# Optimization experiments

Hardware: AMD Instinct MI355X
Metric: run time of the kernel (lower is better)

The kernel has to match this reference:

```python
"""Hybrid parallel-branch decoder trunk (2 layers).

Each layer:  x += W_out( sum_n sigmoid(G_n h) * (y_n P_n) ),  h = RMSNorm(x)
  with four causal token mixers y_n run in parallel on the same h, all fed by
  ONE combined input projection of h whose columns are partitioned among
  (A) chunked gMLP spatial gating, (B) DSA-style indexer-selected sparse attention,
  (C) chunkwise-parallel mLSTM, (D) gated short convolution, plus the branch gates;
  then x += W_down(relu(W_up RMSNorm(x))^2).
Input  x: (BATCH, SEQ, D_MODEL) float32; per-layer parameters are stacked on a
leading DEPTH axis.  Output: (BATCH, SEQ, D_MODEL).
"""
import jax, jax.numpy as jnp
from jax import lax
import numpy as np

D_MODEL = 1024
BATCH = 4
SEQ = 4096
DEPTH = 2

N_BRANCH = 4
BRANCH_W = 256
SGU_GROUPS = 4
SGU_GD = BRANCH_W // SGU_GROUPS
SGU_CHUNK = 128
ATT_HEADS = 4
ATT_HD = 64
IDX_HEADS = 8
IDX_HD = 64
TOPK_MAX = 256
QBLOCK = 128
ROPE_THETA = 10000.0
MLSTM_HEADS = 4
MLSTM_HD = 64
MLSTM_CHUNK = 128
CONV_WIDTH = 3
D_FF = 4 * D_MODEL
EPS = 1e-6

SPLIT_SIZES = (
    BRANCH_W, BRANCH_W,
    ATT_HEADS * ATT_HD, ATT_HEADS * ATT_HD, ATT_HEADS * ATT_HD,
    IDX_HEADS * IDX_HD, IDX_HD, IDX_HEADS,
    MLSTM_HEADS * MLSTM_HD, MLSTM_HEADS * MLSTM_HD, MLSTM_HEADS * MLSTM_HD, MLSTM_HEADS * MLSTM_HD,
    MLSTM_HEADS, MLSTM_HEADS,
    BRANCH_W, BRANCH_W, BRANCH_W,
    N_BRANCH * D_MODEL,
)
IN_W = sum(SPLIT_SIZES)


def rms_norm(x, g):
    xf = x.astype(jnp.float32)
    y = xf * lax.rsqrt(jnp.mean(xf * xf, axis=-1, keepdims=True) + EPS)
    return (y * g.astype(jnp.float32)).astype(x.dtype)


def layer_norm_nobias(x, g):
    xf = x.astype(jnp.float32)
    mu = jnp.mean(xf, axis=-1, keepdims=True)
    var = jnp.mean(jnp.square(xf - mu), axis=-1, keepdims=True)
    return ((xf - mu) * lax.rsqrt(var + EPS) * g.astype(jnp.float32)).astype(x.dtype)


def rotary(x, pos):
    d = x.shape[-1]
    half = d // 2
    inv = jnp.float32(ROPE_THETA) ** (-jnp.arange(half, dtype=jnp.float32) * 2.0 / d)
    ang = pos.astype(jnp.float32)[:, None] * inv[None, :]
    cos = jnp.cos(ang)[None, :, None, :]
    sin = jnp.sin(ang)[None, :, None, :]
    xf = x.astype(jnp.float32)
    x1, x2 = xf[..., :half], xf[..., half:]
    return jnp.concatenate([x1 * cos - x2 * sin, x2 * cos + x1 * sin], axis=-1).astype(x.dtype)


def sgu_mix(u, v, norm_g, w_s, b_s):
    bn, s, w = v.shape
    v = rms_norm(v, norm_g).reshape(bn, s // SGU_CHUNK, SGU_CHUNK, SGU_GROUPS, SGU_GD)
    mask = jnp.tril(jnp.ones((SGU_CHUNK, SGU_CHUNK), dtype=w_s.dtype))
    mixed = jnp.einsum('gts,bcsgd->bctgd', w_s * mask, v) + b_s.T[:, :, None]
    return u * mixed.reshape(bn, s, w)


def dsa_attention(q, k, v, q_idx, k_idx, w_idx):
    bn, s = q.shape[:2]
    n_sel = min(TOPK_MAX, s // 4)
    nb = s // QBLOCK
    kpos = jnp.arange(s)

    def to_blocks(a):
        return jnp.moveaxis(a.reshape((bn, nb, QBLOCK) + a.shape[2:]), 1, 0)

    def one_block(args):
        blk, qb, qib, wb = args
        tpos = blk * QBLOCK + jnp.arange(QBLOCK)
        rel = jax.nn.relu(jnp.einsum('bqhd,bsd->bqhs', qib, k_idx).astype(jnp.float32) * (IDX_HD ** -0.5))
        score = jnp.einsum('bqh,bqhs->bqs', wb.astype(jnp.float32) * (IDX_HEADS ** -0.5), rel)
        causal = kpos[None, :] <= tpos[:, None]
        score = jnp.where(causal[None], score, -jnp.inf)
        _, idx = lax.top_k(score, n_sel)
        valid = idx <= tpos[None, :, None]
        ks = jax.vmap(lambda a, i: a[i])(k, idx)
        vs = jax.vmap(lambda a, i: a[i])(v, idx)
        logits = jnp.einsum('bqhd,bqkhd->bhqk', qb, ks).astype(jnp.float32) * (ATT_HD ** -0.5)
        logits = jnp.where(valid[:, None], logits, -jnp.inf)
        p = jax.nn.softmax(logits, axis=-1).astype(vs.dtype)
        return jnp.einsum('bhqk,bqkhd->bqhd', p, vs)

    out = lax.map(one_block, (jnp.arange(nb), to_blocks(q), to_blocks(q_idx), to_blocks(w_idx)))
    return jnp.moveaxis(out, 0, 1).reshape(bn, s, -1)


def mlstm_chunkwise(q, k, v, i_pre, f_pre):
    bn, s, nh, d = q.shape
    nc = s // MLSTM_CHUNK
    L = MLSTM_CHUNK

    def chunks(a):
        a = a.astype(jnp.float32).reshape((bn, nc, L) + a.shape[2:])
        return jnp.moveaxis(a, (1, 3), (0, 2))

    xs = (chunks(q), chunks(k * (d ** -0.5)), chunks(v), chunks(i_pre), chunks(f_pre))
    tril = jnp.tril(jnp.ones((L, L), dtype=bool))

    def step(carry, inp):
        c_st, n_st, m_st = carry
        qc, kc, vc, ig, fg = inp
        b = jnp.cumsum(jax.nn.log_sigmoid(fg), axis=-1)
        dmat = jnp.where(tril, b[..., :, None] - b[..., None, :] + ig[..., None, :], -jnp.inf)
        inter = b + m_st[..., None]
        mj = jnp.maximum(inter, jnp.max(dmat, axis=-1))
        a = jnp.exp(dmat - mj[..., None]) * jnp.einsum('bhjd,bhsd->bhjs', qc, kc)
        w_inter = jnp.exp(inter - mj)
        num = w_inter[..., None] * jnp.einsum('bhjd,bhde->bhje', qc, c_st) + jnp.einsum('bhjs,bhse->bhje', a, vc)
        den = w_inter * jnp.einsum('bhjd,bhd->bhj', qc, n_st) + jnp.sum(a, axis=-1)
        h = num / jnp.maximum(jnp.abs(den), jnp.exp(-mj))[..., None]
        b_last = b[..., -1]
        m_new = mj[..., -1]
        wk = jnp.exp(b_last[..., None] - b + ig - m_new[..., None])
        decay = jnp.exp(b_last + m_st - m_new)
        c_new = decay[..., None, None] * c_st + jnp.einsum('bhs,bhsd,bhse->bhde', wk, kc, vc)
        n_new = decay[..., None] * n_st + jnp.einsum('bhs,bhsd->bhd', wk, kc)
        return (c_new, n_new, m_new), h

    init = (jnp.zeros((bn, nh, d, d), jnp.float32), jnp.zeros((bn, nh, d), jnp.float32),
            jnp.zeros((bn, nh), jnp.float32))
    _, hs = lax.scan(step, init, xs)
    return jnp.moveaxis(hs, (0, 2), (1, 3)).reshape(bn, s, nh, d)


def short_conv(b_gate, c_gate, x_in, w):
    z = c_gate * x_in
    y = lax.conv_general_dilated(z, w[:, None, :], window_strides=(1,), padding=[(CONV_WIDTH - 1, 0)],
                                 dimension_numbers=('NWC', 'WIO', 'NWC'), feature_group_count=z.shape[-1])
    return b_gate * y


def hybrid_mixer(h, pos, w_in, sgu_norm, sgu_w, sgu_b, q_norm, k_norm, kidx_norm,
                 i_bias, f_bias, mlstm_norm, conv_w, w_branch, w_out):
    bn, s, _ = h.shape
    proj = h @ w_in
    offsets = np.cumsum(SPLIT_SIZES)[:-1].tolist()
    (a_u, a_v, b_q, b_k, b_v, b_qi, b_ki, b_wi, c_q, c_k, c_v, c_o, c_i, c_f,
     d_b, d_c, d_x, g) = jnp.split(proj, offsets, axis=-1)

    def heads(a, nh):
        return a.reshape(bn, s, nh, -1)

    y_a = sgu_mix(jax.nn.gelu(a_u), jax.nn.gelu(a_v), sgu_norm, sgu_w, sgu_b)
    q = rotary(rms_norm(heads(b_q, ATT_HEADS), q_norm), pos)
    k = rotary(rms_norm(heads(b_k, ATT_HEADS), k_norm), pos)
    v = heads(b_v, ATT_HEADS)
    qi = rotary(heads(b_qi, IDX_HEADS), pos)
    ki = rotary(layer_norm_nobias(b_ki, kidx_norm)[:, :, None, :], pos)[:, :, 0, :]
    y_b = dsa_attention(q, k, v, qi, ki, b_wi)
    hc = mlstm_chunkwise(heads(c_q, MLSTM_HEADS), heads(c_k, MLSTM_HEADS), heads(c_v, MLSTM_HEADS),
                         c_i + i_bias, c_f + f_bias).astype(h.dtype)
    hc = rms_norm(hc, mlstm_norm.reshape(MLSTM_HEADS, MLSTM_HD)).reshape(bn, s, -1)
    y_c = jax.nn.sigmoid(c_o) * hc
    y_d = short_conv(d_b, d_c, d_x, conv_w)
    gates = jax.nn.sigmoid(g.reshape(bn, s, N_BRANCH, D_MODEL))
    merged = gates[:, :, 0] * (y_a @ w_branch[0])
    merged = merged + gates[:, :, 1] * (y_b @ w_branch[1])
    merged = merged + gates[:, :, 2] * (y_c @ w_branch[2])
    merged = merged + gates[:, :, 3] * (y_d @ w_branch[3])
    return merged @ w_out


def squared_relu_mlp(h, w_up, w_down):
    return jnp.square(jax.nn.relu(h @ w_up)) @ w_down


def setup_inputs(seed: int = 0) -> dict:
    key = jax.random.key(seed)
    ks = jax.random.split(key, 20)
    f32 = jnp.float32

    def nrm(k, shape, scale):
        return jax.random.normal(k, shape, f32) * scale

    def gain(k, shape):
        return 1.0 + 0.02 * jax.random.normal(k, shape, f32)

    f_bias = jnp.linspace(3.0, 6.0, MLSTM_HEADS, dtype=f32)[None, :] + 0.1 * jax.random.normal(ks[11], (DEPTH, MLSTM_HEADS), f32)
    return {
        "x": nrm(ks[0], (BATCH, SEQ, D_MODEL), 1.0),
        "ln_mix": gain(ks[1], (DEPTH, D_MODEL)),
        "w_in": nrm(ks[2], (DEPTH, D_MODEL, IN_W), D_MODEL ** -0.5),
        "sgu_norm": gain(ks[3], (DEPTH, BRANCH_W)),
        "sgu_w": nrm(ks[4], (DEPTH, SGU_GROUPS, SGU_CHUNK, SGU_CHUNK), SGU_CHUNK ** -0.5),
        "sgu_b": gain(ks[5], (DEPTH, SGU_GROUPS, SGU_CHUNK)),
        "q_norm": gain(ks[6], (DEPTH, ATT_HD)),
        "k_norm": gain(ks[7], (DEPTH, ATT_HD)),
        "kidx_norm": gain(ks[8], (DEPTH, IDX_HD)),
        "mlstm_i_bias": nrm(ks[10], (DEPTH, MLSTM_HEADS), 0.1),
        "mlstm_f_bias": f_bias,
        "mlstm_norm": gain(ks[12], (DEPTH, MLSTM_HEADS * MLSTM_HD)),
        "conv_w": nrm(ks[13], (DEPTH, CONV_WIDTH, BRANCH_W), CONV_WIDTH ** -0.5),
        "w_branch": nrm(ks[14], (DEPTH, N_BRANCH, BRANCH_W, D_MODEL), BRANCH_W ** -0.5),
        "w_out": nrm(ks[15], (DEPTH, D_MODEL, D_MODEL), D_MODEL ** -0.5),
        "ln_mlp": gain(ks[16], (DEPTH, D_MODEL)),
        "w_up": nrm(ks[17], (DEPTH, D_MODEL, D_FF), D_MODEL ** -0.5),
        "w_down": nrm(ks[18], (DEPTH, D_FF, D_MODEL), D_FF ** -0.5),
    }


def reference(x, ln_mix, w_in, sgu_norm, sgu_w, sgu_b, q_norm, k_norm, kidx_norm,
              mlstm_i_bias, mlstm_f_bias, mlstm_norm, conv_w, w_branch, w_out,
              ln_mlp, w_up, w_down):
    pos = jnp.arange(x.shape[1], dtype=jnp.int32)
    for l in range(DEPTH):
        h = rms_norm(x, ln_mix[l])
        x = x + hybrid_mixer(h, pos, w_in[l], sgu_norm[l], sgu_w[l], sgu_b[l], q_norm[l], k_norm[l],
                             kidx_norm[l], mlstm_i_bias[l], mlstm_f_bias[l], mlstm_norm[l],
                             conv_w[l], w_branch[l], w_out[l])
        h = rms_norm(x, ln_mlp[l])
        x = x + squared_relu_mlp(h, w_up[l], w_down[l])
    return x
```

## Files before the change

### kernel.hip

```cpp
#define MK_MULTI 0
#include <hip/hip_runtime.h>
#include <hip/hip_cooperative_groups.h>
#include <cstdio>
#include <cstdint>
namespace cg = cooperative_groups;

#define LAS __attribute__((address_space(3)))
typedef unsigned short bf16_t;
typedef short bf16x8 __attribute__((ext_vector_type(8)));
typedef float f32x4 __attribute__((ext_vector_type(4)));
typedef float f32x2 __attribute__((ext_vector_type(2)));
typedef unsigned u32x4 __attribute__((ext_vector_type(4)));
typedef unsigned u32x2 __attribute__((ext_vector_type(2)));

constexpr int D = 1024, NB = 4, S = 4096, M = NB * S, DEPTH = 2, FF = 4096, INW = 7760;
constexpr int O_AU = 0, O_AV = 256, O_BQ = 512, O_BK = 768, O_BV = 1024, O_QI = 1280, O_KI = 1792, O_WI = 1856,
              O_CQ = 1864, O_CK = 2120, O_CV = 2376, O_CO = 2632, O_CI = 2888, O_CF = 2892, O_DB = 2896, O_DC = 3152, O_DX = 3408, O_G = 3664;
constexpr int PW = 3840;
constexpr int P_AU = 0, P_AV = 256, P_Q = 512, P_K = 768, P_V = 1024, P_QI = 1280, P_CQ = 1792, P_CK = 2048, P_CV = 2304, P_CO = 2560,
              P_DB = 2816, P_DC = 3072, P_DX = 3328, P_KI = 3584;
constexpr float EPS = 1e-6f;
constexpr int NWAVES = 8, NT = 512;

constexpr size_t MiB = 1u << 20;
// ... 208 lines not shown
                        for (int n = 0; n < 2; ++n) s += (x1[n][0] + x1[n][1]) + (x1[n][2] + x1[n][3]) + (x2[n][0] + x2[n][1]) + (x2[n][2] + x2[n][3]);
                        s += __shfl_xor(s, 16); s += __shfl_xor(s, 32); const float mu = s * (1.f / 64.f);
#pragma unroll
                        for (int n = 0; n < 2; ++n) { x1[n] = x1[n] - mu; x2[n] = x2[n] - mu; }
                    }
                    if (mode) {
                        float q = 0.f;
#pragma unroll
                        for (int n = 0; n < 2; ++n) { const f32x4 a = x1[n] * x1[n], b = x2[n] * x2[n]; q += (a[0] + a[1]) + (a[2] + a[3]) + (b[0] + b[1]) + (b[2] + b[3]); }
                        q += __shfl_xor(q, 16); q += __shfl_xor(q, 32); const float rr = rsqrtf(q * (1.f / 64.f) + EPS);
#pragma unroll
                        for (int n = 0; n < 2; ++n) { x1[n] = x1[n] * rr * g1[n]; x2[n] = x2[n] * rr * g2[n]; }
                    }
                    f32x4 o1[2], o2[2];
#pragma unroll
                    for (int n = 0; n < 2; ++n) { const f32x4 c = *(const f32x4*)(cs + (size_t)pos * 32 + 8 * fq + 4 * n), s = *(const f32x4*)(sn + (size_t)pos * 32 + 8 * fq + 4 * n);
                        o1[n] = x1[n] * c - x2[n] * s; o2[n] = x2[n] * c + x1[n] * s; }
                    bf16_t* op = P + (size_t)row * PW + 256 * T + 64 * wc + 8 * fq;
                    *(u32x4*)op = pack8(o1[0], o1[1]); *(u32x4*)(op + 32) = pack8(o2[0], o2[1]);
                    if (T == 14) { bf16_t* kp = KI + (size_t)row * 64 + 8 * fq; *(u32x4*)kp = pack8(o1[0], o1[1]); *(u32x4*)(kp + 32) = pack8(o2[0], o2[1]); }
                }
            return;
        }
        const int act = (T <= 1) ? 1 : 0; const float sc = (T == 8) ? 0.125f : 1.0f;
#pragma unroll
        for (int ai = 0; ai < 2; ++ai)
#pragma unroll
            for (int m = 0; m < 4; ++m) {
                const int row = row0 + ai * 128 + m * 16; const float rs = row_scale(ssq, row) * sc;
                bf16_t* op = P + (size_t)row * PW + 256 * T + 32 * wc + 8 * fq; float qv = 0.f;
#pragma unroll
                for (int bj = 0; bj < 2; ++bj) { f32x4 v0 = acc[ai][bj][m][0] * rs, v1 = acc[ai][bj][m][1] * rs;
                    if (act) {
#pragma unroll
                        for (int e = 0; e < 4; ++e) { v0[e] = gelu_tanh_f(v0[e]); v1[e] = gelu_tanh_f(v1[e]); }
                        const f32x4 a2 = v0 * v0, b2 = v1 * v1; qv += ((a2[0] + a2[1]) + (a2[2] + a2[3])) + ((b2[0] + b2[1]) + (b2[2] + b2[3])); }
                    *(u32x4*)(op + bj * 128) = pack8(v0, v1);
                    if (T == 4 || T == 9) { bf16_t* vp = (T == 4 ? VT : CVT) + ((size_t)((row >> 12) * 256 + bj * 128 + 32 * wc + 8 * fq)) * S + (row & (S - 1));
#pragma unroll
                        for (int e = 0; e < 4; ++e) { vp[(size_t)e * S] = (bf16_t)f2bf(v0[e]); vp[(size_t)(4 + e) * S] = (bf16_t)f2bf(v1[e]); } } }
                if (T == 1) { qv += __shfl_xor(qv, 16); qv += __shfl_xor(qv, 32); if (fq == 0) ssqv[(size_t)row * 4 + wc] = qv; }
            }
    }
};

struct EpiPlain {
    static constexpr bool PERM = true;
    bf16_t* O; int ldc; int zcols;
    __device__ __forceinline__ void operator()(const Acc& acc, const Unit& u, int wr, int wc, int fr, int fq) const {
        const int row0 = u.pm * 256 + wr * 64 + fr; const int col0 = u.z * zcols + u.pn * 256 + 32 * wc + 8 * fq;
#pragma unroll
        for (int ai = 0; ai < 2; ++ai)
#pragma unroll
            for (int m = 0; m < 4; ++m) { bf16_t* op = O + (size_t)(row0 + ai * 128 + m * 16) * ldc + col0;
#pragma unroll
                for (int bj = 0; bj < 2; ++bj) *(u32x4*)(op + bj * 128) = pack8(acc[ai][bj][m][0], acc[ai][bj][m][1]); }
    }
};

struct EpiGate {
    static constexpr bool PERM = true;
    bf16_t* MG; const bf16_t* BR; const float* ssq;
    __device__ __forceinline__ void operator()(const Acc& acc, const Unit& u, int wr, int wc, int fr, int fq) const {
        const int row0 = u.pm * 256 + wr * 64 + fr; const int ch0 = u.pn * 64 + 16 * wc + 4 * fq;
#pragma unroll
        for (int ai = 0; ai < 2; ++ai)
#pragma unroll
            for (int m = 0; m < 4; ++m) {
                const int row = row0 + ai * 128 + m * 16; const float rs = row_scale(ssq, row);
                const bf16_t* bp = BR + (size_t)row * 4096 + ch0; f32x4 o = (f32x4){0.f, 0.f, 0.f, 0.f};
#pragma unroll
                for (int bj = 0; bj < 2; ++bj)
#pragma unroll
                    for (int n = 0; n < 2; ++n) { const u32x2 w = *(const u32x2*)(bp + (2 * bj + n) * 1024); const f32x4 a = acc[ai][bj][m][n] * rs;
                        o[0] += sigmoid_f(a[0]) * lo_bf(w.x); o[1] += sigmoid_f(a[1]) * hi_bf(w.x); o[2] += sigmoid_f(a[2]) * lo_bf(w.y); o[3] += sigmoid_f(a[3]) * hi_bf(w.y); }
                u32x2 ow; ow.x = cvt_pk_bf16(o[0], o[1]); ow.y = cvt_pk_bf16(o[2], o[3]);
                *(u32x2*)(MG + (size_t)row * 1024 + ch0) = ow;
            }
    }
};

struct EpiResid {
    static constexpr bool PERM = true;
    const float* res; float* out; bf16_t* XG; const float* gain; float* ssq;
    __device__ __forceinline__ void operator()(const Acc& acc, const Unit& u, int wr, int wc, int fr, int fq) const {
        const int row0 = u.pm * 256 + wr * 64 + fr; const int col0 = u.pn * 256 + 32 * wc + 8 * fq;
        f32x4 gv[2][2];
#pragma unroll
        for (int bj = 0; bj < 2; ++bj)
#pragma unroll
            for (int n = 0; n < 2; ++n) gv[bj][n] = gain ? *(const f32x4*)(gain + col0 + bj * 128 + 4 * n) : (f32x4){1.f, 1.f, 1.f, 1.f};
#pragma unroll
        for (int ai = 0; ai < 2; ++ai)
#pragma unroll
            for (int m = 0; m < 4; ++m) {
                const int row = row0 + ai * 128 + m * 16; const size_t off = (size_t)row * 1024 + col0; float q = 0.f;
#pragma unroll
                for (int bj = 0; bj < 2; ++bj) {
                    const f32x4 r0 = *(const f32x4*)(res + off + bj * 128), r1 = *(const f32x4*)(res + off + bj * 128 + 4);
                    const f32x4 x0 = r0 + acc[ai][bj][m][0], x1 = r1 + acc[ai][bj][m][1];
                    *(f32x4*)(out + off + bj * 128) = x0; *(f32x4*)(out + off + bj * 128 + 4) = x1;
                    const f32x4 a = x0 * x0, b = x1 * x1; q += ((a[0] + a[1]) + (a[2] + a[3])) + ((b[0] + b[1]) + (b[2] + b[3]));
                    *(u32x4*)(XG + off + bj * 128) = pack8(x0 * gv[bj][0], x1 * gv[bj][1]);
                }
                q += __shfl_xor(q, 16); q += __shfl_xor(q, 32);
                if (fq == 0) ssq[(size_t)row * 16 + 4 * u.pn + wc] = q;
            }
    }
};

struct EpiUp {
    static constexpr bool PERM = true;
    bf16_t* H; const float* ssq;
    __device__ __forceinline__ void operator()(const Acc& acc, const Unit& u, int wr, int wc, int fr, int fq) const {
        const int row0 = u.pm * 256 + wr * 64 + fr; const int col0 = u.pn * 256 + 32 * wc + 8 * fq;
#pragma unroll
        for (int ai = 0; ai < 2; ++ai)
#pragma unroll
            for (int m = 0; m < 4; ++m) { const int row = row0 + ai * 128 + m * 16; const float rs = row_scale(ssq, row); bf16_t* op = H + (size_t)row * FF + col0;
#pragma unroll
                for (int bj = 0; bj < 2; ++bj) { f32x4 v0 = acc[ai][bj][m][0] * rs, v1 = acc[ai][bj][m][1] * rs;
#pragma unroll
                    for (int e = 0; e < 4; ++e) { v0[e] = fmaxf(v0[e], 0.f); v1[e] = fmaxf(v1[e], 0.f); }
                    *(u32x4*)(op + bj * 128) = pack8(v0 * v0, v1 * v1); } }
    }
};
}
struct Args {
    const float* in[18]; float* out; unsigned char* ws; int ph_lo, ph_hi; int coop, pad;
};
struct Frame { LAS unsigned char* lds; int tid, lane, wave, G, vcu; };
constexpr int PTR_OFF = LDS_BYTES - 512;
enum { I_X = 0, I_LN_MIX, I_W_IN, I_SGU_NORM, I_SGU_W, I_SGU_B, I_Q_NORM, I_K_NORM, I_KIDX_NORM, I_I_BIAS, I_F_BIAS, I_MNORM, I_CONV_W, I_W_BRANCH, I_W_OUT, I_LN_MLP, I_W_UP, I_W_DOWN, I_OUT, I_WS };
__device__ __forceinline__ unsigned char* ptr_at(const Frame& F, int i) { const LAS unsigned* p = (const LAS unsigned*)(F.lds + PTR_OFF) + 2 * i;
    const unsigned lo = __builtin_amdgcn_readfirstlane(p[0]), hi = __builtin_amdgcn_readfirstlane(p[1]);
    typedef __attribute__((address_space(1))) unsigned char* gptr_t;
    return (unsigned char*)(gptr_t)(((unsigned long long)hi << 32) | lo); }
#define INP(i) ((const float*)ptr_at(F, (i)))
#define WSP(off) (ptr_at(F, I_WS) + (off))
constexpr size_t WS_GT = 512 * 1024;
constexpr size_t WS_RSA = 256 * 1024, WS_RSB = 320 * 1024;
__device__ __forceinline__ size_t maskt_idx(int m, int w) { const int b = m >> 12, t = m & (S - 1); return ((size_t)(b * 64 + (w >> 1)) * S + t) * 2 + (w & 1); }


#define XB_TMO      128
#define XB_XCNT(j)  (256  + 64 * (j))
#define XB_XSUB(j)  (1280 + 64 * (j))
#define XB_XGEN(j)  (2304 + 64 * (j))
#define XB_TOP      3328
#define XB_TOPGEN   3392
#define XCD_BAR_WORDS 3456
#define XB_SPIN_CAP (1u << 22)
constexpr size_t WS_BAR = 64 * 1024;
constexpr size_t CTL_ZERO_BYTES = 128 * 1024;
__device__ __forceinline__ unsigned xb_ld(unsigned* p)              { return __hip_atomic_load(p, __ATOMIC_RELAXED, __HIP_MEMORY_SCOPE_AGENT); }
__device__ __forceinline__ unsigned xb_add(unsigned* p, unsigned v) { return __hip_atomic_fetch_add(p, v, __ATOMIC_RELAXED, __HIP_MEMORY_SCOPE_AGENT); }
__device__ __forceinline__ unsigned xb_xcc_id() { return (unsigned)__builtin_amdgcn_s_getreg((3 << 11) | 20) & 0xFu; }
#define XB_SPIN(cond, bar) do { unsigned _sp = 0; while (cond) { __builtin_amdgcn_s_sleep(1); \
    if ((++_sp & 255u) == 0u) { if (xb_ld(&(bar)[XB_TMO])) break; if (_sp > XB_SPIN_CAP) { atomicAdd(&(bar)[XB_TMO], 1u); break; } } } } while (0)
struct XcdBarrier { unsigned* bar; unsigned x; volatile LAS unsigned* st; };
__device__ __forceinline__ XcdBarrier xcd_barrier_post(unsigned* bar, volatile LAS unsigned* st) {
    XcdBarrier b; b.bar = bar; b.x = xb_xcc_id(); b.st = st;
    if (threadIdx.x == 0) (void)xb_add(&bar[XB_XCNT(b.x)], 1u);
    return b;
}
__device__ __forceinline__ void xcd_barrier_complete(unsigned* bar, unsigned x, unsigned& nloc, unsigned& nx) {
    const unsigned G = gridDim.x * gridDim.y * gridDim.z;
    unsigned sum, cnt, mine, sp = 0u;
    for (;;) {
        sum = 0u; cnt = 0u; mine = 0u;
#pragma unroll
        for (unsigned j = 0; j < 16; ++j) { const unsigned c = xb_ld(&bar[XB_XCNT(j)]); sum += c; cnt += (c > 0u) ? 1u : 0u; mine = (j == x) ? c : mine; }
        if (sum == G) break;
        __builtin_amdgcn_s_sleep(1);
        if ((++sp & 255u) == 0u) { if (xb_ld(&bar[XB_TMO])) break; if (sp > XB_SPIN_CAP) { atomicAdd(&bar[XB_TMO], 1u); break; } }
    }
    nloc = mine > 0u ? mine : 1u; nx = cnt > 0u ? cnt : 1u;
}
__device__ __forceinline__ void xcd_barrier(const XcdBarrier& b) {
    asm volatile("s_waitcnt vmcnt(0)" ::: "memory");
    __syncthreads();
    if (threadIdx.x == 0) {
        unsigned* bar = b.bar;
        __builtin_amdgcn_s_waitcnt(0);
        unsigned nloc = b.st[0], nx = b.st[1];
        if (nloc == 0u) { xcd_barrier_complete(bar, b.x, nloc, nx); b.st[0] = nloc; b.st[1] = nx; }
        const unsigned old = xb_add(&bar[XB_XSUB(b.x)], 1u);
        const unsigned gen = old / nloc;
        if (old + 1u == (gen + 1u) * nloc) {
            __builtin_amdgcn_fence(__ATOMIC_RELEASE, "agent");
            asm volatile("s_waitcnt vmcnt(0)" ::: "memory");
            const unsigned og = xb_add(&bar[XB_TOP], 1u);
            const unsigned tg = og / nx;
            if (og + 1u == (tg + 1u) * nx) xb_add(&bar[XB_TOPGEN], 1u);
            else XB_SPIN(xb_ld(&bar[XB_TOPGEN]) == tg, bar);
            __builtin_amdgcn_fence(__ATOMIC_ACQUIRE, "agent");
            xb_add(&bar[XB_XGEN(b.x)], 1u);
            asm volatile("s_waitcnt vmcnt(0)" ::: "memory");
        } else {
            XB_SPIN(xb_ld(&bar[XB_XGEN(b.x)]) == gen, bar);
            __builtin_amdgcn_fence(__ATOMIC_ACQUIRE, "agent");
            asm volatile("s_waitcnt vmcnt(0)" ::: "memory");
        }
    }
    __syncthreads();
}

__device__ __forceinline__ int win_src(int p) {
    const int T = p >> 8, q = p & 255, bj = q >> 7, wc = (q >> 5) & 3, j = q & 31, hd = 64 * wc + 32 * bj + j;
    switch (T) {
        case 0: return O_AU + q; case 1: return O_AV + q; case 2: return O_BQ + hd; case 3: return O_BK + hd; case 4: return O_BV + q;
        case 5: return O_QI + hd; case 6: return O_QI + 256 + hd; case 7: return O_CQ + q; case 8: return O_CK + q; case 9: return O_CV + q;
        case 10: return O_CO + q; case 11: return O_DB + q; case 12: return O_DC + q; case 13: return O_DX + q;
        default: break;
    }
    if (wc == 0) return O_KI + 32 * bj + j;
    if (wc == 1 && bj == 0 && j < 16) return j < 8 ? O_WI + j : (j < 12 ? O_CI + (j - 8) : O_CF + (j - 12));
    return -1;
}
__device__ __forceinline__ int wg_src(int p) {
    const int pn = p >> 8, q = p & 255, bj = q >> 7, wc = (q >> 5) & 3, fq = (q >> 3) & 3, n = (q >> 2) & 1, e = q & 3;
    return O_G + (2 * bj + n) * 1024 + 64 * pn + 16 * wc + 4 * fq + e;
}
template <int MAP>
__device__ __forceinline__ void conv_item(const float* W, int K, int srcN, bf16_t* WT, LAS float* scr, int item, int nrows, int lane) {
    const int nblk = nrows / 32, kb = item / nblk, nb = item % nblk, k0 = 64 * kb, n0 = 32 * nb;
    const int nn = n0 + (lane & 31); const int src = MAP == 0 ? nn : (MAP == 1 ? win_src(nn) : wg_src(nn));
    float wv_[32]; const float* wp_ = W + (size_t)(k0 + (lane >> 5)) * srcN + (src >= 0 ? src : 0);
#pragma unroll
    for (int i = 0; i < 32; ++i) wv_[i] = __builtin_nontemporal_load(wp_ + (size_t)(2 * i) * srcN);
#pragma unroll
    for (int i = 0; i < 32; ++i) scr[(2 * i + (lane >> 5)) * 33 + (lane & 31)] = src >= 0 ? wv_[i] : 0.f;
    asm volatile("s_waitcnt lgkmcnt(0)" ::: "memory");
    const int c = lane & 7;
#pragma unroll
    for (int j = 0; j < 4; ++j) { const int n = (lane >> 3) + 8 * j; const LAS float* s = scr + (8 * c) * 33 + n;
        u32x4 o; o.x = pk2(s[0 * 33], s[1 * 33]); o.y = pk2(s[2 * 33], s[3 * 33]); o.z = pk2(s[4 * 33], s[5 * 33]); o.w = pk2(s[6 * 33], s[7 * 33]);
        *(u32x4*)(WT + (size_t)(n0 + n) * K + k0 + 8 * c) = o; }
    asm volatile("s_waitcnt lgkmcnt(0)" ::: "memory");
}
__device__ __forceinline__ void convert_mix_weights(Frame& F, int l) {

    LAS float* scr = (LAS float*)(F.lds + F.wave * 16384);
    const int gw = F.vcu * NWAVES + F.wave, NGW = F.G * NWAVES;
    constexpr int I_WIN = (D / 64) * (PW / 32), I_WG = (D / 64) * (4096 / 32), I_BR = (256 / 64) * (1024 / 32), I_OUT = (D / 64) * (D / 32);
    constexpr int NIT = I_WIN + I_WG + 4 * I_BR + I_OUT;
    const float* win = INP(I_W_IN) + (size_t)l * D * INW;
    for (int it = gw; it < NIT; it += NGW) {
        int r = it;
        if (r < I_WIN) { conv_item<1>(win, D, INW, ((bf16_t*)WSP(WS_WIN)), scr, r, PW, F.lane); continue; } r -= I_WIN;
        if (r < I_WG) { conv_item<2>(win, D, INW, ((bf16_t*)WSP(WS_WG)), scr, r, 4096, F.lane); continue; } r -= I_WG;
        if (r < 4 * I_BR) { const int nb = r / I_BR; conv_item<0>(INP(I_W_BRANCH) + ((size_t)l * 4 + nb) * 256 * D, 256, D, ((bf16_t*)WSP(WS_WBR)) + (size_t)nb * 1024 * 256, scr, r % I_BR, 1024, F.lane); continue; } r -= 4 * I_BR;
        conv_item<0>(INP(I_W_OUT) + (size_t)l * D * D, D, D, ((bf16_t*)WSP(WS_WOUT)), scr, r, D, F.lane);
    }
}
__device__ __forceinline__ void convert_mlp_weights(Frame& F, int l) {

    LAS float* scr = (LAS float*)(F.lds + F.wave * 16384);
    const int gw = F.vcu * NWAVES + F.wave, NGW = F.G * NWAVES;
    constexpr int I_UP = (D / 64) * (FF / 32), I_DN = (FF / 64) * (D / 32);
    for (int it = gw; it < I_UP + I_DN; it += NGW) {
        if (it < I_UP) conv_item<0>(INP(I_W_UP) + (size_t)l * D * FF, D, FF, ((bf16_t*)WSP(WS_WUP)), scr, it, FF, F.lane);
        else conv_item<0>(INP(I_W_DOWN) + (size_t)l * FF * D, FF, D, ((bf16_t*)WSP(WS_WDN)), scr, it - I_UP, D, F.lane);
    }
}
__device__ __forceinline__ void prologue_rows(Frame& F) {
    float* COS = (float*)WSP(WS_COS); float* SIN = (float*)WSP(WS_SIN); float* SSQA = (float*)WSP(WS_SSQA); bf16_t* XG = (bf16_t*)WSP(WS_XG); const float* x = INP(I_X); const float* ln_mix = INP(I_LN_MIX);
    const int gt = F.vcu * NT + F.tid, NGT = F.G * NT;
    for (int i = gt; i < S * 32; i += NGT) { const int pos = i >> 5, k = i & 31; const float inv = powf(10000.f, -(float)k * 2.0f / 64.f); const float ang = (float)pos * inv; COS[i] = cosf(ang); SIN[i] = sinf(ang); }
    const int gw = F.vcu * NWAVES + F.wave, NGW = F.G * NWAVES;
    for (int m = gw; m < M; m += NGW) {
        const f32x4* xr = (const f32x4*)(x + (size_t)m * D) + F.lane; const f32x4* gr = (const f32x4*)ln_mix + F.lane;
        unsigned long long* o8 = (unsigned long long*)(XG + (size_t)m * D) + F.lane; float tot = 0.f;
#pragma unroll
        for (int j = 0; j < 4; ++j) { const f32x4 v = xr[64 * j], g = gr[64 * j]; float s = (v[0] * v[0] + v[1] * v[1]) + (v[2] * v[2] + v[3] * v[3]);
            s += __shfl_xor(s, 1); s += __shfl_xor(s, 2); s += __shfl_xor(s, 4); s += __shfl_xor(s, 8);
            tot += s;
            o8[64 * j] = (unsigned long long)pk2(v[0] * g[0], v[1] * g[1]) | ((unsigned long long)pk2(v[2] * g[2], v[3] * g[3]) << 32); }
        tot += __shfl_xor(tot, 16); tot += __shfl_xor(tot, 32);
        if (F.lane == 0) ((float*)WSP(WS_RSA))[m] = rsqrtf(tot * (1.f / 1024.f) + EPS);
    }
}
__device__ __forceinline__ void finalize_rs(Frame& F, size_t ssq_off, size_t rs_off) {
    const float* ssq = (const float*)WSP(ssq_off); float* rs = (float*)WSP(rs_off);
    for (int row = F.vcu * NT + F.tid; row < M; row += F.G * NT) { const f32x4* sp = (const f32x4*)(ssq + (size_t)row * 16); const f32x4 a = sp[0], b = sp[1], c = sp[2], d = sp[3];
        const float t = ((a[0] + a[1]) + (a[2] + a[3])) + ((b[0] + b[1]) + (b[2] + b[3])) + ((c[0] + c[1]) + (c[2] + c[3])) + ((d[0] + d[1]) + (d[2] + d[3]));
        rs[row] = rsqrtf(t * (1.0f / 1024.0f) + EPS); }
}

__device__ __forceinline__ void sgu_simple(Frame& F, int l) {
    bf16_t* PROJ = (bf16_t*)WSP(WS_BIG); bf16_t* Y = (bf16_t*)WSP(WS_Y); const float* sgu_norm = INP(I_SGU_NORM); const float* sgu_w = INP(I_SGU_W); const float* sgu_b = INP(I_SGU_B);
    LAS float* r_s = (LAS float*)F.lds; LAS float* vn = r_s + 128;
    const float* gain = sgu_norm + l * 256; const float* sw = sgu_w + (size_t)l * 4 * 128 * 128; const float* sb = sgu_b + l * 4 * 128;
    for (int item = F.vcu; item < 512; item += F.G) {
        const int g = item & 3, m0 = (item >> 2) * 128;
        for (int i = 0; i < 16; ++i) { const int tok = F.wave * 16 + i; const u32x2 w = *(const u32x2*)(PROJ + (size_t)(m0 + tok) * PW + P_AV + 4 * F.lane);
            const float a = lo_bf(w.x), b = hi_bf(w.x), c = lo_bf(w.y), d = hi_bf(w.y); const float ss = wave_sum((a * a + b * b) + (c * c + d * d));
            if (F.lane == 0) r_s[tok] = rsqrtf(ss * (1.f / 256.f) + EPS); }
        __syncthreads();
        for (int idx = F.tid; idx < 8192; idx += NT) { const int s = idx >> 6, d = idx & 63; vn[idx] = bf2f(PROJ[(size_t)(m0 + s) * PW + P_AV + g * 64 + d]) * r_s[s] * gain[g * 64 + d]; }
        __syncthreads();
        const int d = F.tid & 63, tq = F.tid >> 6;
        for (int tl = tq; tl < 128; tl += 8) { const float* w = sw + ((size_t)g * 128 + tl) * 128; float acc = 0.f;
            for (int s = 0; s <= tl; ++s) acc = fmaf(w[s], vn[s * 64 + d], acc);
            acc += sb[g * 128 + tl];
            Y[(size_t)(m0 + tl) * D + g * 64 + d] = (bf16_t)f2bf(bf2f(PROJ[(size_t)(m0 + tl) * PW + P_AU + g * 64 + d]) * acc); }
        __syncthreads();
    }
}
__device__ __forceinline__ void conv_simple(Frame& F, int l) {
    bf16_t* PROJ = (bf16_t*)WSP(WS_BIG); bf16_t* Y = (bf16_t*)WSP(WS_Y); const float* conv_w = INP(I_CONV_W);
    const float* cw = conv_w + l * 3 * 256;
    for (int i = F.vcu * NT + F.tid; i < M * 32; i += F.G * NT) { const int m = i >> 5, c = (i & 31) * 8, t = m & (S - 1); float acc[8];
#pragma unroll
        for (int e = 0; e < 8; ++e) acc[e] = 0.f;
#pragma unroll
        for (int j = 0; j < 3; ++j) { const int tt = t - 2 + j; if (tt >= 0) { const size_t r = (size_t)(m - 2 + j) * PW; const u32x4 a = *(const u32x4*)(PROJ + r + P_DC + c), x = *(const u32x4*)(PROJ + r + P_DX + c);
                const f32x4 w0 = *(const f32x4*)(cw + j * 256 + c), w1 = *(const f32x4*)(cw + j * 256 + c + 4);
                acc[0] = fmaf(w0[0], lo_bf(a.x) * lo_bf(x.x), acc[0]); acc[1] = fmaf(w0[1], hi_bf(a.x) * hi_bf(x.x), acc[1]); acc[2] = fmaf(w0[2], lo_bf(a.y) * lo_bf(x.y), acc[2]); acc[3] = fmaf(w0[3], hi_bf(a.y) * hi_bf(x.y), acc[3]);
                acc[4] = fmaf(w1[0], lo_bf(a.z) * lo_bf(x.z), acc[4]); acc[5] = fmaf(w1[1], hi_bf(a.z) * hi_bf(x.z), acc[5]); acc[6] = fmaf(w1[2], lo_bf(a.w) * lo_bf(x.w), acc[6]); acc[7] = fmaf(w1[3], hi_bf(a.w) * hi_bf(x.w), acc[7]); } }
        const u32x4 bq = *(const u32x4*)(PROJ + (size_t)m * PW + P_DB + c); u32x4 o;
        o.x = cvt_pk_bf16(lo_bf(bq.x) * acc[0], hi_bf(bq.x) * acc[1]); o.y = cvt_pk_bf16(lo_bf(bq.y) * acc[2], hi_bf(bq.y) * acc[3]); o.z = cvt_pk_bf16(lo_bf(bq.z) * acc[4], hi_bf(bq.z) * acc[5]); o.w = cvt_pk_bf16(lo_bf(bq.w) * acc[6], hi_bf(bq.w) * acc[7]);
        *(u32x4*)(Y + (size_t)m * D + 768 + c) = o; }
}
__device__ __forceinline__ void indexer_simple(Frame& F) {
    float* MISC = (float*)WSP(WS_MISC); unsigned* MASK = (unsigned*)WSP(WS_MASK); bf16_t* PROJ = (bf16_t*)WSP(WS_BIG);
    LAS float* sc = (LAS float*)F.lds; LAS int* red = (LAS int*)(sc + 4096); LAS unsigned* msk = (LAS unsigned*)(red + 16);
    for (int m = F.vcu; m < M; m += F.G) {
        const int t = m & (S - 1), b0 = m - t, n = t + 1;
        if (n <= 256) { if (F.tid < 128) { const int lo = 32 * F.tid; MASK[maskt_idx(m, F.tid)] = (lo + 32 <= n) ? 0xffffffffu : (lo >= n ? 0u : ((1u << (n - lo)) - 1u)); } continue; }
        float qreg[8], wh[8];
#pragma unroll
        for (int h = 0; h < 8; ++h) { qreg[h] = bf2f(PROJ[(size_t)m * PW + P_QI + h * 64 + F.lane]); wh[h] = MISC[(size_t)m * 16 + h] * 0.35355339059327373f; }
        for (int s0 = 0; s0 < n; s0 += NT) {
            const int s = s0 + F.tid, sc_ = s < n ? s : n - 1; const u32x4* kr = (const u32x4*)(PROJ + (size_t)(b0 + sc_) * PW + P_KI);
            float kf[64];
#pragma unroll
            for (int i = 0; i < 8; ++i) { const u32x4 w = kr[i]; kf[8 * i] = lo_bf(w.x); kf[8 * i + 1] = hi_bf(w.x); kf[8 * i + 2] = lo_bf(w.y); kf[8 * i + 3] = hi_bf(w.y); kf[8 * i + 4] = lo_bf(w.z); kf[8 * i + 5] = hi_bf(w.z); kf[8 * i + 6] = lo_bf(w.w); kf[8 * i + 7] = hi_bf(w.w); }
            float acc = 0.f;
#pragma unroll
            for (int h = 0; h < 8; ++h) { float d0 = 0.f, d1 = 0.f;
#pragma unroll
                for (int e = 0; e < 64; e += 2) { d0 = fmaf(__builtin_bit_cast(float, __builtin_amdgcn_readlane(__builtin_bit_cast(int, qreg[h]), e)), kf[e], d0);
                                                   d1 = fmaf(__builtin_bit_cast(float, __builtin_amdgcn_readlane(__builtin_bit_cast(int, qreg[h]), e + 1)), kf[e + 1], d1); }
                acc += wh[h] * fmaxf((d0 + d1) * 0.125f, 0.f); }
            if (s < n) sc[s] = acc;
        }
        __syncthreads();
        unsigned Tk = 0u;
        for (int bit = 31; bit >= 0; --bit) {
            const unsigned cand = Tk | (1u << bit); int c = 0;
            for (int s = F.tid; s < n; s += NT) c += (fkey(sc[s]) >= cand) ? 1 : 0;
            c = wave_sum_i(c); if (F.lane == 0) red[F.wave] = c; __syncthreads();
            int tot = 0;
#pragma unroll
            for (int w = 0; w < 8; ++w) tot += red[w];
            __syncthreads();
            if (tot >= 256) Tk = cand;
        }
        int cg_ = 0, ce = 0;
        for (int s = F.tid; s < n; s += NT) { const unsigned k = fkey(sc[s]); cg_ += k > Tk ? 1 : 0; ce += k == Tk ? 1 : 0; }
// ... 515 lines not shown
        f32x16 acc;
#pragma unroll
        for (int r = 0; r < 16; ++r) acc[r] = 0.f;
        float nsum = 0.f;
        const bf16_t* vp = CVT + (size_t)(b * 256 + h * 64 + 32 * et + r32) * S + c * 128 + 8 * hi;
        bf16x8 af[8];
#pragma unroll
        for (int ks = 0; ks < 8; ++ks) af[ks] = *(const bf16x8*)(vp + 16 * ks);
#pragma unroll
        for (int ks = 0; ks < 8; ++ks) {
            const LAS unsigned char* kp = kt + (16 * ks + 8 * hi) * KROWB + (32 * dt + r32) * 2; unsigned e8[8];
#pragma unroll
            for (int jj = 0; jj < 8; ++jj) e8[jj] = *(const LAS bf16_t*)(kp + jj * KROWB);
            u32x4 bw; bw.x = e8[0] | (e8[1] << 16); bw.y = e8[2] | (e8[3] << 16); bw.z = e8[4] | (e8[5] << 16); bw.w = e8[6] | (e8[7] << 16);
#pragma unroll
            for (int jj = 0; jj < 8; ++jj) nsum += __uint_as_float(e8[jj] << 16);
            acc = __builtin_amdgcn_mfma_f32_32x32x16_bf16(af[ks], __builtin_bit_cast(bf16x8, bw), acc, 0, 0, 0);
        }
        float* st = STATE + (size_t)item * STATE_STRIDE;
#pragma unroll
        for (int r = 0; r < 16; ++r) st[(32 * et + (r & 3) + 8 * (r >> 2) + 4 * hi) * 64 + 32 * dt + r32] = acc[r];
        nsum += __shfl_xor(nsum, 32);
        if (et == 0 && hi == 0) st[4096 + 32 * dt + r32] = nsum;
        if (lg == 0) st[4160] = Bc;
        __syncthreads();
    }
}
#ifndef MK_MULTI
#define MK_MULTI 0
#endif
constexpr int N_PHASES = 1 + 10 * DEPTH;

__global__ void __launch_bounds__(NT, 2) mk_fwd(Args args) {
    extern __shared__ __attribute__((aligned(16))) unsigned char lds_raw[];
    Frame F;
    F.lds = (LAS unsigned char*)lds_raw; F.tid = threadIdx.x; F.lane = F.tid & 63; F.wave = __builtin_amdgcn_readfirstlane(F.tid >> 6);
    F.G = gridDim.x; { const int bx_ = blockIdx.x; F.vcu = (F.G % 8 == 0) ? (bx_ % 8) * (F.G / 8) + bx_ / 8 : bx_; }
    if (F.tid < 20) { const unsigned long long pv = F.tid < 18 ? (unsigned long long)args.in[F.tid < 18 ? F.tid : 0] : (F.tid == 18 ? (unsigned long long)args.out : (unsigned long long)args.ws);
        *(LAS unsigned long long*)(F.lds + PTR_OFF + 8 * F.tid) = pv; }
    if (F.tid < 2) *(LAS unsigned*)(F.lds + PTR_OFF + 256 + 4 * F.tid) = 0u;
    __syncthreads();
    XcdBarrier xbar; xbar.bar = (unsigned*)(args.ws + WS_BAR); xbar.x = 0; xbar.st = (volatile LAS unsigned*)(F.lds + PTR_OFF + 256);
    if (args.coop) xbar = xcd_barrier_post((unsigned*)(args.ws + WS_BAR), (volatile LAS unsigned*)(F.lds + PTR_OFF + 256));
    const int lo = args.ph_lo, hi = args.ph_hi; const bool coop = args.coop != 0;
#define RUN(k) (lo <= (k) && (k) < hi)
#define LAUNDER() asm volatile("" : "+v"(F.tid), "+v"(F.lane))
#define SEAM(k) do { if (coop && RUN(k) && RUN((k) + 1)) { if ((k) == 0) cg::this_grid().sync(); else xcd_barrier(xbar); } } while (0)
    const int bx = (int)blockIdx.x;

    if (RUN(0)) { LAUNDER(); convert_mix_weights(F, 0); prologue_rows(F);
        if (blockIdx.x == 0 && F.tid < DEPTH * 192) { const int l_ = F.tid / 192, r_ = F.tid % 192, w_ = r_ / 64, i_ = r_ % 64; ((float*)WSP(WS_GT))[F.tid] = INP(I_Q_NORM + w_)[l_ * 64 + i_]; } }
    SEAM(0);
#pragma unroll 1
    for (int l = 0; l < DEPTH; ++l) {
        const int pb = 1 + 10 * l;
        if (RUN(pb + 0)) { LAUNDER();
            pg8::Gemm<D, D, D, 256u * D * 2, 0, 256u * D * 2, 0> g{(const bf16_t*)WSP(WS_XG), (const bf16_t*)WSP(WS_WIN)};
            pg8::StaticOrder So; So.init(M, PW, F.G, bx);
            epi::EpiProj E{(bf16_t*)WSP(WS_BIG), (float*)WSP(WS_MISC), (const float*)WSP(WS_RSA), (const float*)WSP(WS_COS), (const float*)WSP(WS_SIN), (const float*)WSP(WS_GT) + l * 192, (bf16_t*)WSP(WS_VT), (bf16_t*)WSP(WS_KI), (bf16_t*)WSP(WS_CVT), (float*)WSP(WS_SSQV)};
            pg8::gemm_phase<epi::EpiProj, pg8::StaticOrder, true>(F.lds, g, So, E, F.tid);
        }
        SEAM(pb + 0);
        if (RUN(pb + 1)) { LAUNDER(); sgu_mfma(F, l); conv_simple(F, l); indexer_mfma(F); mlstm1_mfma(F, l); }
        SEAM(pb + 1);
        if (RUN(pb + 2)) { LAUNDER(); attn_mfma(F, l); mlstm2_mfma(F, l); }
        SEAM(pb + 2);
        if (RUN(pb + 3)) { LAUNDER();
            pg8::Gemm<256, D, 256, 256u * D * 2, 256u * 2, 256u * 256 * 2, 1024u * 256 * 2> g{(const bf16_t*)WSP(WS_Y), (const bf16_t*)WSP(WS_WBR)};
            pg8::SuperOrder<0> So; So.init(F.G, bx);
            epi::EpiPlain E{(bf16_t*)WSP(WS_BIG), 4096, 1024};
            pg8::gemm_phase<epi::EpiPlain, pg8::SuperOrder<0>, true>(F.lds, g, So, E, F.tid);
        }
        if (coop && RUN(pb + 3) && RUN(pb + 4)) { asm volatile("s_waitcnt vmcnt(0)" ::: "memory"); __syncthreads(); __builtin_amdgcn_fence(__ATOMIC_ACQUIRE, "agent"); asm volatile("s_waitcnt vmcnt(0)" ::: "memory"); __syncthreads(); }
        if (RUN(pb + 4)) { LAUNDER();
            pg8::Gemm<D, D, D, 256u * D * 2, 0, 256u * D * 2, 0> g{(const bf16_t*)WSP(WS_XG), (const bf16_t*)WSP(WS_WG)};
            pg8::SuperOrder<1> So; So.init(F.G, bx);
            epi::EpiGate E{(bf16_t*)WSP(WS_MG), (const bf16_t*)WSP(WS_BIG), (const float*)WSP(WS_RSA)};
            pg8::gemm_phase<epi::EpiGate, pg8::SuperOrder<1>, true>(F.lds, g, So, E, F.tid);
        }
        SEAM(pb + 4);
        if (RUN(pb + 5)) { LAUNDER();
            pg8::Gemm<D, D, D, 256u * D * 2, 0, 256u * D * 2, 0> g{(const bf16_t*)WSP(WS_MG), (const bf16_t*)WSP(WS_WOUT)};
            pg8::StaticOrder So; So.init(M, D, F.G, bx);
            float* outp = (float*)ptr_at(F, I_OUT); epi::EpiResid E{l == 0 ? INP(I_X) : (const float*)outp, outp, (bf16_t*)WSP(WS_XG), INP(I_LN_MLP) + l * D, (float*)WSP(WS_SSQB)};
            pg8::gemm_phase<epi::EpiResid, pg8::StaticOrder, true>(F.lds, g, So, E, F.tid);
            __syncthreads();
            convert_mlp_weights(F, l);
        }
        SEAM(pb + 5);
        if (RUN(pb + 6)) { LAUNDER(); finalize_rs(F, WS_SSQB, WS_RSB); }
        SEAM(pb + 6);
        if (RUN(pb + 7)) { LAUNDER();
            pg8::Gemm<D, D, D, 256u * D * 2, 0, 256u * D * 2, 0> g{(const bf16_t*)WSP(WS_XG), (const bf16_t*)WSP(WS_WUP)};
            pg8::StaticOrder So; So.init(M, FF, F.G, bx);
            epi::EpiUp E{(bf16_t*)WSP(WS_BIG), (const float*)WSP(WS_RSB)};
            pg8::gemm_phase<epi::EpiUp, pg8::StaticOrder, true>(F.lds, g, So, E, F.tid);
            if (l + 1 < DEPTH) { __syncthreads(); convert_mix_weights(F, l + 1); }
        }
        SEAM(pb + 7);
        if (RUN(pb + 8)) { LAUNDER();
            pg8::Gemm<FF, FF, FF, 256u * FF * 2, 0, 256u * FF * 2, 0> g{(const bf16_t*)WSP(WS_BIG), (const bf16_t*)WSP(WS_WDN)};
            pg8::StaticOrder So; So.init(M, D, F.G, bx);
            float* outp = (float*)ptr_at(F, I_OUT); epi::EpiResid E{(const float*)outp, outp, (bf16_t*)WSP(WS_XG), (l + 1 < DEPTH) ? INP(I_LN_MIX) + (l + 1) * D : nullptr, (float*)WSP(WS_SSQA)};
            pg8::gemm_phase<epi::EpiResid, pg8::StaticOrder, true>(F.lds, g, So, E, F.tid);
        }
        SEAM(pb + 8);
        if (RUN(pb + 9)) { LAUNDER(); if (l + 1 < DEPTH) finalize_rs(F, WS_SSQA, WS_RSA); }
        SEAM(pb + 9);
    }
#undef RUN
#undef SEAM
}

extern "C" void kernel_launch(void* const* d_in, const int* in_sizes, int n_in, void* d_out, int out_size, void* d_ws, size_t ws_size, hipStream_t stream) {
    static int grid = 0;
    if (grid == 0) {
        if (n_in != 18 || in_sizes[0] != M * D || out_size != M * D || ws_size < WS_END) { fprintf(stderr, "kernel_launch: unexpected shapes (n_in %d, in0 %d, out %d, ws %zu)\n", n_in, n_in > 0 ? in_sizes[0] : -1, out_size, ws_size); grid = -1; return; }
        int dev = 0, cus = 0, per_cu = 0;
        if (hipGetDevice(&dev) != hipSuccess || hipDeviceGetAttribute(&cus, hipDeviceAttributeMultiprocessorCount, dev) != hipSuccess) { grid = -1; return; }
        if (hipFuncSetAttribute((const void*)mk_fwd, hipFuncAttributeMaxDynamicSharedMemorySize, LDS_BYTES) != hipSuccess) { fprintf(stderr, "kernel_launch: hipFuncSetAttribute failed\n"); grid = -1; return; }
        if (hipOccupancyMaxActiveBlocksPerMultiprocessor(&per_cu, (const void*)mk_fwd, NT, LDS_BYTES) != hipSuccess || per_cu < 1) { fprintf(stderr, "kernel_launch: occupancy query says %d\n", per_cu); (void)hipGetLastError(); per_cu = 1; }
        grid = cus;
    }
    if (grid < 0) return;
    if (hipMemsetAsync((char*)d_ws + WS_CTL, 0, CTL_ZERO_BYTES, stream) != hipSuccess) { fprintf(stderr, "kernel_launch: memset failed\n"); return; }
    Args a{};
    for (int i = 0; i < 18; ++i) a.in[i] = (const float*)d_in[i];
    a.out = (float*)d_out; a.ws = (unsigned char*)d_ws;
#if MK_MULTI
    for (int p = 0; p < N_PHASES; ++p) { a.ph_lo = p; a.ph_hi = p + 1; a.coop = 0; hipLaunchKernelGGL(mk_fwd, dim3(grid), dim3(NT), LDS_BYTES, stream, a); }
#else
    a.ph_lo = 0; a.ph_hi = N_PHASES - 1; a.coop = 1;
    void* kargs[] = {&a};
    hipError_t e = hipLaunchCooperativeKernel((const void*)mk_fwd, dim3(grid), dim3(NT), kargs, LDS_BYTES, stream);
    if (e != hipSuccess) fprintf(stderr, "kernel_launch: cooperative launch failed: %s (grid %d)\n", hipGetErrorString(e), grid);
#endif
}
```

Before: 2.017 ms.

## Fold RMSNorm gains into weights and keep residual stream in bf16

The RMSNorm gains are now multiplied into the W_in, gate and W_up weights during their bf16 conversion, so activation epilogues write unscaled values. The residual stream between phases now lives only in the bf16 XG buffer instead of an fp32 output plus a bf16 copy. Only the final down-projection writes fp32 output. This roughly halves residual read/write traffic in the epilogues, but it accumulates the residual in bf16, which loses precision across layers.

```diff
diff --git a/kernel.hip b/kernel.hip
--- a/kernel.hip
+++ b/kernel.hip
@@ -314,14 +314,9 @@
 
 struct EpiResid {
     static constexpr bool PERM = true;
-    const float* res; float* out; bf16_t* XG; const float* gain; float* ssq;
+    const float* resf; bf16_t* X; float* outf; float* ssq;
     __device__ __forceinline__ void operator()(const Acc& acc, const Unit& u, int wr, int wc, int fr, int fq) const {
         const int row0 = u.pm * 256 + wr * 64 + fr; const int col0 = u.pn * 256 + 32 * wc + 8 * fq;
-        f32x4 gv[2][2];
-#pragma unroll
-        for (int bj = 0; bj < 2; ++bj)
-#pragma unroll
-            for (int n = 0; n < 2; ++n) gv[bj][n] = gain ? *(const f32x4*)(gain + col0 + bj * 128 + 4 * n) : (f32x4){1.f, 1.f, 1.f, 1.f};
 #pragma unroll
         for (int ai = 0; ai < 2; ++ai)
 #pragma unroll
@@ -329,14 +324,16 @@
                 const int row = row0 + ai * 128 + m * 16; const size_t off = (size_t)row * 1024 + col0; float q = 0.f;
 #pragma unroll
                 for (int bj = 0; bj < 2; ++bj) {
-                    const f32x4 r0 = *(const f32x4*)(res + off + bj * 128), r1 = *(const f32x4*)(res + off + bj * 128 + 4);
+                    f32x4 r0, r1;
+                    if (resf) { r0 = *(const f32x4*)(resf + off + bj * 128); r1 = *(const f32x4*)(resf + off + bj * 128 + 4); }
+                    else { const u32x4 w = *(const u32x4*)(X + off + bj * 128); r0 = (f32x4){lo_bf(w.x), hi_bf(w.x), lo_bf(w.y), hi_bf(w.y)}; r1 = (f32x4){lo_bf(w.z), hi_bf(w.z), lo_bf(w.w), hi_bf(w.w)}; }
                     const f32x4 x0 = r0 + acc[ai][bj][m][0], x1 = r1 + acc[ai][bj][m][1];
-                    *(f32x4*)(out + off + bj * 128) = x0; *(f32x4*)(out + off + bj * 128 + 4) = x1;
-                    const f32x4 a = x0 * x0, b = x1 * x1; q += ((a[0] + a[1]) + (a[2] + a[3])) + ((b[0] + b[1]) + (b[2] + b[3]));
-                    *(u32x4*)(XG + off + bj * 128) = pack8(x0 * gv[bj][0], x1 * gv[bj][1]);
+                    if (outf) { *(f32x4*)(outf + off + bj * 128) = x0; *(f32x4*)(outf + off + bj * 128 + 4) = x1; }
+                    else {
+                        const f32x4 a = x0 * x0, b = x1 * x1; q += ((a[0] + a[1]) + (a[2] + a[3])) + ((b[0] + b[1]) + (b[2] + b[3]));
+                        *(u32x4*)(X + off + bj * 128) = pack8(x0, x1); }
                 }
-                q += __shfl_xor(q, 16); q += __shfl_xor(q, 32);
-                if (fq == 0) ssq[(size_t)row * 16 + 4 * u.pn + wc] = q;
+                if (!outf) { q += __shfl_xor(q, 16); q += __shfl_xor(q, 32); if (fq == 0) ssq[(size_t)row * 16 + 4 * u.pn + wc] = q; }
             }
     }
 };
@@ -455,14 +452,14 @@
     return O_G + (2 * bj + n) * 1024 + 64 * pn + 16 * wc + 4 * fq + e;
 }
 template <int MAP>
-__device__ __forceinline__ void conv_item(const float* W, int K, int srcN, bf16_t* WT, LAS float* scr, int item, int nrows, int lane) {
+__device__ __forceinline__ void conv_item(const float* W, int K, int srcN, bf16_t* WT, LAS float* scr, int item, int nrows, int lane, const float* gain = nullptr) {
     const int nblk = nrows / 32, kb = item / nblk, nb = item % nblk, k0 = 64 * kb, n0 = 32 * nb;
     const int nn = n0 + (lane & 31); const int src = MAP == 0 ? nn : (MAP == 1 ? win_src(nn) : wg_src(nn));
     float wv_[32]; const float* wp_ = W + (size_t)(k0 + (lane >> 5)) * srcN + (src >= 0 ? src : 0);
 #pragma unroll
     for (int i = 0; i < 32; ++i) wv_[i] = __builtin_nontemporal_load(wp_ + (size_t)(2 * i) * srcN);
 #pragma unroll
-    for (int i = 0; i < 32; ++i) scr[(2 * i + (lane >> 5)) * 33 + (lane & 31)] = src >= 0 ? wv_[i] : 0.f;
+    for (int i = 0; i < 32; ++i) scr[(2 * i + (lane >> 5)) * 33 + (lane & 31)] = src >= 0 ? (gain ? wv_[i] * gain[k0 + 2 * i + (lane >> 5)] : wv_[i]) : 0.f;
     asm volatile("s_waitcnt lgkmcnt(0)" ::: "memory");
     const int c = lane & 7;
 #pragma unroll
@@ -477,11 +474,11 @@
     const int gw = F.vcu * NWAVES + F.wave, NGW = F.G * NWAVES;
     constexpr int I_WIN = (D / 64) * (PW / 32), I_WG = (D / 64) * (4096 / 32), I_BR = (256 / 64) * (1024 / 32), I_OUT = (D / 64) * (D / 32);
     constexpr int NIT = I_WIN + I_WG + 4 * I_BR + I_OUT;
-    const float* win = INP(I_W_IN) + (size_t)l * D * INW;
+    const float* win = INP(I_W_IN) + (size_t)l * D * INW; const float* gmix = INP(I_LN_MIX) + l * D;
     for (int it = gw; it < NIT; it += NGW) {
         int r = it;
-        if (r < I_WIN) { conv_item<1>(win, D, INW, ((bf16_t*)WSP(WS_WIN)), scr, r, PW, F.lane); continue; } r -= I_WIN;
-        if (r < I_WG) { conv_item<2>(win, D, INW, ((bf16_t*)WSP(WS_WG)), scr, r, 4096, F.lane); continue; } r -= I_WG;
+        if (r < I_WIN) { conv_item<1>(win, D, INW, ((bf16_t*)WSP(WS_WIN)), scr, r, PW, F.lane, gmix); continue; } r -= I_WIN;
+        if (r < I_WG) { conv_item<2>(win, D, INW, ((bf16_t*)WSP(WS_WG)), scr, r, 4096, F.lane, gmix); continue; } r -= I_WG;
         if (r < 4 * I_BR) { const int nb = r / I_BR; conv_item<0>(INP(I_W_BRANCH) + ((size_t)l * 4 + nb) * 256 * D, 256, D, ((bf16_t*)WSP(WS_WBR)) + (size_t)nb * 1024 * 256, scr, r % I_BR, 1024, F.lane); continue; } r -= 4 * I_BR;
         conv_item<0>(INP(I_W_OUT) + (size_t)l * D * D, D, D, ((bf16_t*)WSP(WS_WOUT)), scr, r, D, F.lane);
     }
@@ -492,7 +489,7 @@
     const int gw = F.vcu * NWAVES + F.wave, NGW = F.G * NWAVES;
     constexpr int I_UP = (D / 64) * (FF / 32), I_DN = (FF / 64) * (D / 32);
     for (int it = gw; it < I_UP + I_DN; it += NGW) {
-        if (it < I_UP) conv_item<0>(INP(I_W_UP) + (size_t)l * D * FF, D, FF, ((bf16_t*)WSP(WS_WUP)), scr, it, FF, F.lane);
+        if (it < I_UP) conv_item<0>(INP(I_W_UP) + (size_t)l * D * FF, D, FF, ((bf16_t*)WSP(WS_WUP)), scr, it, FF, F.lane, INP(I_LN_MLP) + l * D);
         else conv_item<0>(INP(I_W_DOWN) + (size_t)l * FF * D, FF, D, ((bf16_t*)WSP(WS_WDN)), scr, it - I_UP, D, F.lane);
     }
 }
@@ -502,13 +499,13 @@
     for (int i = gt; i < S * 32; i += NGT) { const int pos = i >> 5, k = i & 31; const float inv = powf(10000.f, -(float)k * 2.0f / 64.f); const float ang = (float)pos * inv; COS[i] = cosf(ang); SIN[i] = sinf(ang); }
     const int gw = F.vcu * NWAVES + F.wave, NGW = F.G * NWAVES;
     for (int m = gw; m < M; m += NGW) {
-        const f32x4* xr = (const f32x4*)(x + (size_t)m * D) + F.lane; const f32x4* gr = (const f32x4*)ln_mix + F.lane;
+        const f32x4* xr = (const f32x4*)(x + (size_t)m * D) + F.lane;
         unsigned long long* o8 = (unsigned long long*)(XG + (size_t)m * D) + F.lane; float tot = 0.f;
 #pragma unroll
-        for (int j = 0; j < 4; ++j) { const f32x4 v = xr[64 * j], g = gr[64 * j]; float s = (v[0] * v[0] + v[1] * v[1]) + (v[2] * v[2] + v[3] * v[3]);
+        for (int j = 0; j < 4; ++j) { const f32x4 v = xr[64 * j]; float s = (v[0] * v[0] + v[1] * v[1]) + (v[2] * v[2] + v[3] * v[3]);
             s += __shfl_xor(s, 1); s += __shfl_xor(s, 2); s += __shfl_xor(s, 4); s += __shfl_xor(s, 8);
             tot += s;
-            o8[64 * j] = (unsigned long long)pk2(v[0] * g[0], v[1] * g[1]) | ((unsigned long long)pk2(v[2] * g[2], v[3] * g[3]) << 32); }
+            o8[64 * j] = (unsigned long long)pk2(v[0], v[1]) | ((unsigned long long)pk2(v[2], v[3]) << 32); }
         tot += __shfl_xor(tot, 16); tot += __shfl_xor(tot, 32);
         if (F.lane == 0) ((float*)WSP(WS_RSA))[m] = rsqrtf(tot * (1.f / 1024.f) + EPS);
     }
@@ -1190,7 +1187,7 @@
         if (RUN(pb + 5)) { LAUNDER();
             pg8::Gemm<D, D, D, 256u * D * 2, 0, 256u * D * 2, 0> g{(const bf16_t*)WSP(WS_MG), (const bf16_t*)WSP(WS_WOUT)};
             pg8::StaticOrder So; So.init(M, D, F.G, bx);
-            float* outp = (float*)ptr_at(F, I_OUT); epi::EpiResid E{l == 0 ? INP(I_X) : (const float*)outp, outp, (bf16_t*)WSP(WS_XG), INP(I_LN_MLP) + l * D, (float*)WSP(WS_SSQB)};
+            epi::EpiResid E{l == 0 ? INP(I_X) : nullptr, (bf16_t*)WSP(WS_XG), nullptr, (float*)WSP(WS_SSQB)};
             pg8::gemm_phase<epi::EpiResid, pg8::StaticOrder, true>(F.lds, g, So, E, F.tid);
             __syncthreads();
             convert_mlp_weights(F, l);
@@ -1209,7 +1206,7 @@
         if (RUN(pb + 8)) { LAUNDER();
             pg8::Gemm<FF, FF, FF, 256u * FF * 2, 0, 256u * FF * 2, 0> g{(const bf16_t*)WSP(WS_BIG), (const bf16_t*)WSP(WS_WDN)};
             pg8::StaticOrder So; So.init(M, D, F.G, bx);
-            float* outp = (float*)ptr_at(F, I_OUT); epi::EpiResid E{(const float*)outp, outp, (bf16_t*)WSP(WS_XG), (l + 1 < DEPTH) ? INP(I_LN_MIX) + (l + 1) * D : nullptr, (float*)WSP(WS_SSQA)};
+            epi::EpiResid E{nullptr, (bf16_t*)WSP(WS_XG), (l + 1 < DEPTH) ? nullptr : (float*)ptr_at(F, I_OUT), (float*)WSP(WS_SSQA)};
             pg8::gemm_phase<epi::EpiResid, pg8::StaticOrder, true>(F.lds, g, So, E, F.tid);
         }
         SEAM(pb + 8);
```

Measured after the change: 1.945 ms. 1.04x faster.
